# Kernel optimization log

Hardware: AMD Instinct MI355X
Metric: run time of the kernel (lower is better)

The kernel has to match this reference:

```python
import jax, jax.numpy as jnp
from jax import lax

D_MODEL = 1024
BATCH = 8
SEQ = 2048
DEPTH = 1
DEC_BATCH = 16
DEC_SEQ = 2048

GRID_W = 64
N_MEM = 256
MLSTM_HEADS = 4
MLSTM_DH = D_MODEL // 8
MLSTM_W = MLSTM_HEADS * MLSTM_DH
MLSTM_CHUNK = 128
ATTN_DH = 128
ATTN_HEADS = D_MODEL // ATTN_DH
KV_HEADS = 2
ATTN_GROUP = ATTN_HEADS // KV_HEADS
ATTN_W = ATTN_HEADS * ATTN_DH
Q_BLOCK = 128
ROPE_AXIS_DIM = ATTN_DH // 2
ROPE_THETA = 10000.0
MEM_HEADS = 4
MEM_DH = 128
MEM_W = MEM_HEADS * MEM_DH
N_BRANCH = 3
D_FF = ((8 * D_MODEL // 3 + 127) // 128) * 128
CONV_W = 3
DEEPNORM_ALPHA = (2.0 * DEPTH) ** 0.25
DEEPNORM_BETA = (8.0 * DEPTH) ** -0.25
LN_EPS = 1e-5
IN_SPLITS = (MLSTM_W, MLSTM_W, MLSTM_W, MLSTM_W, 4 * MLSTM_HEADS,
             ATTN_W, KV_HEADS * ATTN_DH, KV_HEADS * ATTN_DH, MEM_W, N_BRANCH * D_MODEL)
IN_W = sum(IN_SPLITS)


def layer_norm(x, g, b):
    xf = x.astype(jnp.float32)
    mu = jnp.mean(xf, axis=-1, keepdims=True)
    xc = xf - mu
    var = jnp.mean(xc * xc, axis=-1, keepdims=True)
    return (xc * lax.rsqrt(var + LN_EPS) * g.astype(jnp.float32) + b.astype(jnp.float32)).astype(x.dtype)


def rms_norm(x, g):
    xf = x.astype(jnp.float32)
    return (xf * lax.rsqrt(jnp.mean(xf * xf, axis=-1, keepdims=True) + LN_EPS) * g.astype(jnp.float32)).astype(x.dtype)


def split_cols(x, sizes):
    out, start = [], 0
    for s in sizes:
        out.append(x[..., start:start + s])
        start += s
    return out


def dwconv_centred(x, w, b):
    T = x.shape[1]
    pad = CONV_W // 2
    xp = jnp.pad(x, ((0, 0), (pad, pad), (0, 0)))
    y = xp[:, 0:T] * w[0] + b
    for j in range(1, CONV_W):
        y = y + xp[:, j:j + T] * w[j]
    return y


def mlstm_chunkwise(q, k, v, log_i, log_f):
    B, T, H, dk = q.shape
    L = MLSTM_CHUNK
    NC = T // L

    def chunks(a):
        return jnp.moveaxis(a.reshape(B, NC, L, H, -1), 3, 1)

    q = chunks(q)
    k = chunks(k) * (dk ** -0.5)
    v = chunks(v)
    li = chunks(log_i[..., None])[..., 0]
    lf = chunks(log_f[..., None])[..., 0]
    bl = jnp.cumsum(lf, axis=-1)
    g = bl[..., -1]

    a = g[..., None] - bl + li
    ma = jnp.max(a, axis=-1)
    wa = jnp.exp(a - ma[..., None])
    kv_chunk = jnp.einsum('bhcl,bhcld,bhcle->bhcde', wa, k, v)
    n_chunk = jnp.einsum('bhcl,bhcld->bhcd', wa, k)

    def step(carry, inp):
        C, n, m = carry
        kv_c, n_c, g_c, ma_c = inp
        m_new = jnp.maximum(g_c + m, ma_c)
        sp = jnp.exp(g_c + m - m_new)
        sc = jnp.exp(ma_c - m_new)
        C_new = sp[..., None, None] * C + sc[..., None, None] * kv_c
        n_new = sp[..., None] * n + sc[..., None] * n_c
        return (C_new, n_new, m_new), (C, n, m)

    init = (jnp.zeros((B, H, dk, v.shape[-1]), jnp.float32),
            jnp.zeros((B, H, dk), jnp.float32),
            jnp.zeros((B, H), jnp.float32))
    xs = (jnp.moveaxis(kv_chunk, 2, 0), jnp.moveaxis(n_chunk, 2, 0),
          jnp.moveaxis(g, 2, 0), jnp.moveaxis(ma, 2, 0))
    _, (C_prev, n_prev, m_prev) = lax.scan(step, init, xs)
    C_prev = jnp.moveaxis(C_prev, 0, 2)
    n_prev = jnp.moveaxis(n_prev, 0, 2)
    m_prev = jnp.moveaxis(m_prev, 0, 2)

    D = bl[..., :, None] - bl[..., None, :] + li[..., None, :]
    mask = jnp.tril(jnp.ones((L, L), dtype=bool))
    D = jnp.where(mask, D, -jnp.inf)
    inter_log = bl + m_prev[..., None]
    m_t = jnp.maximum(inter_log, jnp.max(D, axis=-1))
    s = jnp.einsum('bhctd,bhcsd->bhcts', q, k) * jnp.exp(D - m_t[..., None])
    w_inter = jnp.exp(inter_log - m_t)
    num = (jnp.einsum('bhcts,bhcse->bhcte', s, v)
           + w_inter[..., None] * jnp.einsum('bhctd,bhcde->bhcte', q, C_prev))
    den = jnp.sum(s, axis=-1) + w_inter * jnp.einsum('bhctd,bhcd->bhct', q, n_prev)
    h = num / jnp.maximum(jnp.abs(den), jnp.exp(-m_t))[..., None]
    return jnp.moveaxis(h, 1, 3).reshape(B, T, H, -1)


def bidirectional_mlstm(q, k, v, gate_pre):
    B, T, H, _ = q.shape
    gt = gate_pre.reshape(B, T, 4, H)
    h_f = mlstm_chunkwise(q, k, v, gt[:, :, 0], jax.nn.log_sigmoid(gt[:, :, 1]))
    flip = lambda a: a[:, ::-1]
    h_b = flip(mlstm_chunkwise(flip(q), flip(k), flip(v), flip(gt[:, :, 2]),
                               flip(jax.nn.log_sigmoid(gt[:, :, 3]))))
    return h_f + h_b


def head_layer_norm(h, g):
    B, T, H, dv = h.shape
    mu = jnp.mean(h, axis=-1, keepdims=True)
    hc = h - mu
    var = jnp.mean(hc * hc, axis=-1, keepdims=True)
    return (hc * lax.rsqrt(var + LN_EPS)).reshape(B, T, H * dv) * g.astype(jnp.float32)


def axial_rope_angles(T):
    rows = T // GRID_W
    row = jnp.repeat(jnp.arange(rows, dtype=jnp.float32), GRID_W)
    col = jnp.tile(jnp.arange(GRID_W, dtype=jnp.float32), rows)
    inv_freq = ROPE_THETA ** (-jnp.arange(0, ROPE_AXIS_DIM, 2, dtype=jnp.float32) / ROPE_AXIS_DIM)
    return row[:, None] * inv_freq, col[:, None] * inv_freq


def rotate_axis(x, ang):
    cos = jnp.cos(ang)[None, :, None, :]
    sin = jnp.sin(ang)[None, :, None, :]
    half = ROPE_AXIS_DIM // 2
    x1, x2 = x[..., :half], x[..., half:]
    return jnp.concatenate([x1 * cos - x2 * sin, x2 * cos + x1 * sin], axis=-1)


def apply_axial_rope(x, ang_row, ang_col):
    xf = x.astype(jnp.float32)
    out = jnp.concatenate([rotate_axis(xf[..., :ROPE_AXIS_DIM], ang_row),
                           rotate_axis(xf[..., ROPE_AXIS_DIM:], ang_col)], axis=-1)
    return out.astype(x.dtype)


def blocked_attention(q, k, v):
    B, T, Hkv, G, dh = q.shape
    NB = T // Q_BLOCK
    qb = jnp.moveaxis(q.reshape(B, NB, Q_BLOCK, Hkv, G, dh), 1, 0)
    scale = dh ** -0.5

    def one_block(qblk):
        s = jnp.einsum('bqhgd,bkhd->bhgqk', qblk, k).astype(jnp.float32) * scale
        p = jax.nn.softmax(s, axis=-1).astype(v.dtype)
        return jnp.einsum('bhgqk,bkhd->bqhgd', p, v)

    o = lax.map(one_block, qb)
    return jnp.moveaxis(o, 0, 1).reshape(B, T, Hkv * G * dh)


def token_mixing(x, mem, w_in, mlstm_gate_bias, mlstm_conv_w, mlstm_conv_b, mlstm_norm_g,
                 attn_q_norm_g, attn_k_norm_g, w_mem_kv, w_branch_mlstm, w_branch_attn,
                 w_branch_mem, w_out):
    B, T, _ = x.shape
    proj = x @ w_in
    q_m, k_m, v_m, o_m, g_m, q_a, k_a, v_a, q_c, g_br = split_cols(proj, IN_SPLITS)

    qk_m = jax.nn.silu(dwconv_centred(jnp.concatenate([q_m, k_m], axis=-1), mlstm_conv_w, mlstm_conv_b))
    heads_m = lambda a: a.reshape(B, T, MLSTM_HEADS, MLSTM_DH).astype(jnp.float32)
    h_m = bidirectional_mlstm(heads_m(qk_m[..., :MLSTM_W]), heads_m(qk_m[..., MLSTM_W:]), heads_m(v_m),
                              (g_m + mlstm_gate_bias).astype(jnp.float32))
    h_m = head_layer_norm(h_m, mlstm_norm_g).astype(x.dtype) * jax.nn.sigmoid(o_m)

    ang_r, ang_c = axial_rope_angles(T)
    qa = apply_axial_rope(rms_norm(q_a.reshape(B, T, ATTN_HEADS, ATTN_DH), attn_q_norm_g), ang_r, ang_c)
    ka = apply_axial_rope(rms_norm(k_a.reshape(B, T, KV_HEADS, ATTN_DH), attn_k_norm_g), ang_r, ang_c)
    h_a = blocked_attention(qa.reshape(B, T, KV_HEADS, ATTN_GROUP, ATTN_DH), ka,
                            v_a.reshape(B, T, KV_HEADS, ATTN_DH))

    M = mem.shape[1]
    kv_c = mem @ w_mem_kv
    k_c = kv_c[..., :MEM_W].reshape(B, M, MEM_HEADS, MEM_DH)
    v_c = kv_c[..., MEM_W:].reshape(B, M, MEM_HEADS, MEM_DH)
    s_c = jnp.einsum('bthd,bmhd->bhtm', q_c.reshape(B, T, MEM_HEADS, MEM_DH), k_c).astype(jnp.float32) * (MEM_DH ** -0.5)
    p_c = jax.nn.softmax(s_c, axis=-1).astype(v_c.dtype)
    h_c = jnp.einsum('bhtm,bmhd->bthd', p_c, v_c).reshape(B, T, MEM_W)

    gates = jax.nn.sigmoid(g_br.reshape(B, T, N_BRANCH, D_MODEL))
    merged = (gates[:, :, 0] * (h_m @ w_branch_mlstm)
              + gates[:, :, 1] * (h_a @ w_branch_attn)
              + gates[:, :, 2] * (h_c @ w_branch_mem))
    return merged @ w_out


def conv_ffn(x, w_ffn_up, ffn_conv_w, ffn_conv_b, w_ffn_down):
    u = dwconv_centred(x @ w_ffn_up, ffn_conv_w, ffn_conv_b)
    return (jax.nn.gelu(u[..., :D_FF]) * u[..., D_FF:]) @ w_ffn_down


def encoder_trunk(x, mem, ln_in_g, ln_in_b, w_in, mlstm_gate_bias, mlstm_conv_w, mlstm_conv_b,
                  mlstm_norm_g, attn_q_norm_g, attn_k_norm_g, w_mem_kv, w_branch_mlstm,
                  w_branch_attn, w_branch_mem, w_out, ln1_g, ln1_b, w_ffn_up, ffn_conv_w,
                  ffn_conv_b, w_ffn_down, ln2_g, ln2_b):
    x = layer_norm(x, ln_in_g, ln_in_b)
    for l in range(DEPTH):
        mixed = token_mixing(x, mem, w_in[l], mlstm_gate_bias[l], mlstm_conv_w[l], mlstm_conv_b[l],
                             mlstm_norm_g[l], attn_q_norm_g[l], attn_k_norm_g[l], w_mem_kv[l],
                             w_branch_mlstm[l], w_branch_attn[l], w_branch_mem[l], w_out[l])
        x = layer_norm(DEEPNORM_ALPHA * x + mixed, ln1_g[l], ln1_b[l])
        ff = conv_ffn(x, w_ffn_up[l], ffn_conv_w[l], ffn_conv_b[l], w_ffn_down[l])
        x = layer_norm(DEEPNORM_ALPHA * x + ff, ln2_g[l], ln2_b[l])
    return x


def setup_inputs(seed: int = 0) -> dict:
    key = jax.random.key(seed)
    ks = jax.random.split(key, 32)
    f32 = jnp.float32
    nrm = lambda i, shape, scale: jax.random.normal(ks[i], shape, f32) * scale
    fb = jnp.linspace(3.0, 6.0, MLSTM_HEADS, dtype=f32)
    zh = jnp.zeros((MLSTM_HEADS,), f32)
    gate_base = jnp.concatenate([zh, fb, zh, fb])
    return {
        "x_prompt": nrm(0, (BATCH, SEQ, D_MODEL), 1.0),
        "x_sample": nrm(1, (DEC_BATCH, DEC_SEQ, D_MODEL), 1.0),
        "mem_prompt": nrm(2, (BATCH, N_MEM, D_MODEL), 1.0),
        "mem_sample": nrm(3, (DEC_BATCH, N_MEM, D_MODEL), 1.0),
        "ln_in_g": 1.0 + nrm(4, (D_MODEL,), 0.02),
        "ln_in_b": nrm(5, (D_MODEL,), 0.02),
# ... rest of the reference not shown
```

## Files before the change

kernel.hip:

```cpp
#include <hip/hip_runtime.h>
#include <hip/hip_cooperative_groups.h>
#include <cstdio>
#include <cstdint>
namespace cg = cooperative_groups;
#define ENABLE_MIX 1
#define MIX_MLSTM 1
#define MIX_GQA 1
namespace pg8 {
#define PG8_LAS __attribute__((address_space(3)))
typedef unsigned short bf16_t;
typedef short bf16x8 __attribute__((ext_vector_type(8)));
typedef float f32x4 __attribute__((ext_vector_type(4)));
typedef unsigned u32x4 __attribute__((ext_vector_type(4)));
constexpr int BM = 256, BK = 64, HALF = 128, HTB = HALF * BK * 2  , STAGE_BYTES = 8 * HTB, NXCD = 8, WGM = 8;

__host__ __device__ __forceinline__ int lds_byte(int r, int c) { const int st = (r >> 4) * 2 + (c >> 5), rr = r & 15, cc = c & 31, ob = rr * 64 + cc * 2; return st * 1024 + (ob ^ (((ob >> 9) & 1) << 5)); }
__host__ __device__ __forceinline__ void stage_rc(int b, int& R, int& C) { const int st = b / 1024, sb = b % 1024, swz = sb ^ (((sb >> 9) & 1) << 5); R = (st >> 1) * 16 + swz / 64; C = (st & 1) * 32 + (swz % 64) / 2; }
__host__ __device__ __forceinline__ int perm32(int rho) { const int n = rho >> 4, i = rho & 15; return 8 * (i >> 2) + 4 * n + (i & 3); }

struct Unit { int pm, pn; };
struct Gemm { const bf16_t* A; const bf16_t* Bt; int M, N, K; };

struct StaticOrder {
    int nM, nN, nwg, G, c;
// ... 294 lines not shown
    LDS_WAIT(); asm volatile("" ::: "memory");
    const int c = lane & 7;
#pragma unroll
    for (int j = 0; j < 4; ++j) { const int n = (lane >> 3) + 8 * j; const LAS float* s = scr + (8 * c) * 33 + n;
        v4u o; o.x = pk2(s[0 * 33], s[1 * 33]); o.y = pk2(s[2 * 33], s[3 * 33]); o.z = pk2(s[4 * 33], s[5 * 33]); o.w = pk2(s[6 * 33], s[7 * 33]);
        *(GAS v4u*)(WT + (size_t)(n0dst + n) * K + k0 + 8 * c) = o; }
    LDS_WAIT(); asm volatile("" ::: "memory");
}
__device__ __forceinline__ void ln_row(const float* src, const float* g, const float* b, float* of32, bf16_t* obf, float* stats, int lane) {
    const GAS f32x4* xr = (const GAS f32x4*)src + lane;
    f32x4 v[4]; float s = 0.f;
#pragma unroll
    for (int j = 0; j < 4; ++j) { v[j] = xr[64 * j]; s += (v[j].x + v[j].y) + (v[j].z + v[j].w); }
    const float mean = wave_sum(s) * (1.f / DM); float s2 = 0.f;
#pragma unroll
    for (int j = 0; j < 4; ++j) { v[j] = v[j] - mean; s2 += (v[j].x * v[j].x + v[j].y * v[j].y) + (v[j].z * v[j].z + v[j].w * v[j].w); }
    const float rstd = 1.f / sqrtf(wave_sum(s2) * (1.f / DM) + LN_EPS);
    if (stats && lane == 0) { stats[0] = mean; stats[1] = rstd; }
#pragma unroll
    for (int j = 0; j < 4; ++j) { const f32x4 gv = ((const GAS f32x4*)g)[lane + 64 * j], bv = ((const GAS f32x4*)b)[lane + 64 * j];
        const f32x4 o = v[j] * rstd * gv + bv;
        if (of32) ((GAS f32x4*)of32)[lane + 64 * j] = o;
        if (obf) { v2u w; w.x = pk2(o.x, o.y); w.y = pk2(o.z, o.w); ((GAS v2u*)obf)[lane + 64 * j] = w; } }
}
__device__ __forceinline__ float gelu_tanh(float x) {
    const float u = 0.7978845608028654f * (x + 0.044715f * x * x * x);
    const float e = __expf(2.f * u);
    const float th = 1.f - 2.f * __builtin_amdgcn_rcpf(e + 1.f);
    return 0.5f * x * (1.f + th);
}
#define XB_TMO      128
#define XB_XCNT(j)  (256  + 64 * (j))
#define XB_XSUB(j)  (1280 + 64 * (j))
#define XB_XGEN(j)  (2304 + 64 * (j))
#define XB_TOP      3328
#define XB_TOPGEN   3392
#define XCD_BAR_WORDS 3456
#define XB_SPIN_CAP (1u << 18)

__device__ __forceinline__ unsigned xb_ld(unsigned* p)              { return __hip_atomic_load(p, __ATOMIC_RELAXED, __HIP_MEMORY_SCOPE_AGENT); }
__device__ __forceinline__ unsigned xb_add(unsigned* p, unsigned v) { return __hip_atomic_fetch_add(p, v, __ATOMIC_RELAXED, __HIP_MEMORY_SCOPE_AGENT); }
__device__ __forceinline__ unsigned xb_xcc_id() { return (unsigned)__builtin_amdgcn_s_getreg((3 << 11) | 20) & 0xFu; }
#define XB_SPIN(cond, bar) do { unsigned _sp = 0; while (cond) { __builtin_amdgcn_s_sleep(1); \
    if ((++_sp & 255u) == 0u) { if (xb_ld(&(bar)[XB_TMO])) break; if (_sp > XB_SPIN_CAP) { atomicAdd(&(bar)[XB_TMO], 1u); break; } } } } while (0)

struct XcdBarrier {
// ... 220 lines not shown
    const v4u z = {0u, 0u, 0u, 0u};
    const v4u c = *(const GAS v4u*)p;
    const v4u a = (t > 0) ? *(const GAS v4u*)(p - 1024) : z;
    const v4u n = (t < SEQ - 1) ? *(const GAS v4u*)(p + 1024) : z;
#pragma unroll
    for (int q = 0; q < 4; ++q) {
        const float yl = w[0][2 * q] * bflo(a[q]) + w[1][2 * q] * bflo(c[q]) + w[2][2 * q] * bflo(n[q]) + b[2 * q];
        const float yh = w[0][2 * q + 1] * bfhi(a[q]) + w[1][2 * q + 1] * bfhi(c[q]) + w[2][2 * q + 1] * bfhi(n[q]) + b[2 * q + 1];
        o[2 * q] = yl * pg8::sigm(yl); o[2 * q + 1] = yh * pg8::sigm(yh); }
}
__device__ __forceinline__ void ld_convw(const float* cw, const float* cb, int col, float (&w)[3][8], float (&b)[8]) {
#pragma unroll
    for (int j = 0; j < 3; ++j)
#pragma unroll
        for (int e = 0; e < 8; ++e) w[j][e] = cw[j * 1024 + col + e];
#pragma unroll
    for (int e = 0; e < 8; ++e) b[e] = cb[col + e];
}
__device__ __forceinline__ bf16x8 pack8(const float (&o)[8], float s) {
    u32x4 w = {att::cvtpk(o[0] * s, o[1] * s), att::cvtpk(o[2] * s, o[3] * s), att::cvtpk(o[4] * s, o[5] * s), att::cvtpk(o[6] * s, o[7] * s)};
    return *reinterpret_cast<bf16x8*>(&w); }
#define ML_PK(L, H) (bf16x8){L[0], L[1], L[2], L[3], H[0], H[1], H[2], H[3]}

__device__ __forceinline__ void scan_item(const bf16_t* QKM, const bf16_t* VM, const float* GT, const float* cw, const float* cb, bf16_t* CT, float* NP, float* MP,
                                          int b, int h, int dir, char* lds) {
    int tid_ = threadIdx.x; asm volatile("" : "+v"(tid_));
    const int tid = tid_, wid = tid >> 6, lane = tid & 63, hi = lane >> 5;
    float* WA = (float*)(lds + ML_WA); float* SM = (float*)(lds + ML_SM);
#pragma unroll
    for (int cc = 0; cc < 2; ++cc) {
        const int c = 2 * wid + cc, s0 = 128 * c + 2 * lane; const float* gp = GT + (size_t)(b * SEQ + s0) * 16 + 8 * dir + h;
        const float li0 = gp[0], li1 = gp[16], lf0 = logsig(gp[4]), lf1 = logsig(gp[20]);
        const float s = lf0 + lf1, incl = wscan_add(s, lane), bl1 = incl, bl0 = incl - lf1, gtot = __shfl(incl, 63);
        float a0, a1;
        if (dir == 0) { a0 = gtot - bl0 + li0; a1 = gtot - bl1 + li1; } else { a0 = bl0 - lf0 + li0; a1 = bl1 - lf1 + li1; }
        const float ma = wave_max(fmaxf(a0, a1));
        WA[s0] = expf(a0 - ma); WA[s0 + 1] = expf(a1 - ma);
        if (lane == 0) { SM[c] = gtot; SM[16 + c] = ma; }
    }
    __syncthreads();
    if (tid == 0) { float m = 0.f;
        for (int k = 0; k < 16; ++k) { const int c = dir ? 15 - k : k; const float gc = SM[c], ma = SM[16 + c], mn = fmaxf(gc + m, ma);
            SM[64 + c] = m; SM[32 + c] = expf(gc + m - mn); SM[48 + c] = expf(ma - mn); m = mn; } }
    __syncthreads();
    const int a = wid >> 1, dbase = 2 * (wid & 1);
    f32x16 acc0 = {}, acc1 = {}, nacc = {};
    const int sr = tid >> 4, sc = (tid & 15) * 8, vst0 = att::v_st(sr, sc), vst1 = att::v_st(32 + sr, sc);
    const int lbase = (int)(uintptr_t)lds;
    const int vbK = lbase + ML_KT + att::v_rd_base(lane) + a * 512, vbV = lbase + ML_VT + att::v_rd_base(lane) + dbase * 512;
    float w[3][8], bb[8]; ld_convw(cw, cb, 512 + h * 128 + sc, w, bb);
    const bf16x8 ones = {0x3F80, 0x3F80, 0x3F80, 0x3F80, 0x3F80, 0x3F80, 0x3F80, 0x3F80};
    const size_t idx0 = (size_t)((b * 4 + h) * 2 + dir) * 16;
    for (int k = 0; k < 16; ++k) {
        const int c = dir ? 15 - k : k; const size_t idx = idx0 + c;
        { bf16_t* ct = CT + idx * 16384; const int cl = lane & 31;
#pragma unroll
          for (int q = 0; q < 4; ++q) { const int dk = 32 * a + 8 * q + 4 * hi;
              v2u o0; o0.x = att::cvtpk(acc0[4 * q], acc0[4 * q + 1]); o0.y = att::cvtpk(acc0[4 * q + 2], acc0[4 * q + 3]);
              v2u o1; o1.x = att::cvtpk(acc1[4 * q], acc1[4 * q + 1]); o1.y = att::cvtpk(acc1[4 * q + 2], acc1[4 * q + 3]);
              *(GAS v2u*)(ct + (32 * dbase + cl) * 128 + dk) = o0; *(GAS v2u*)(ct + (32 * (dbase + 1) + cl) * 128 + dk) = o1; }
          if (dbase == 0 && cl == 0) {
#pragma unroll
              for (int r = 0; r < 16; ++r) NP[idx * 128 + 32 * a + att::crow(r, hi)] = nacc[r]; }
          if (tid == 0) MP[idx] = SM[64 + c]; }
        { const float sp = SM[32 + c];
#pragma unroll
          for (int r = 0; r < 16; ++r) { acc0[r] *= sp; acc1[r] *= sp; nacc[r] *= sp; } }
        { const float scs = SM[48 + c] * DKS;
#pragma unroll
          for (int tl = 0; tl < 2; ++tl)
#pragma unroll
              for (int hf = 0; hf < 2; ++hf) { const int sl = 64 * tl + 32 * hf + sr, t = 128 * c + sl; const size_t row = (size_t)b * SEQ + t;
                  float o[8]; conv_silu8(QKM + row * 1024 + 512 + h * 128 + sc, t, w, bb, o);
                  *(bf16x8*)(lds + ML_KT + tl * 16384 + (hf ? vst1 : vst0)) = pack8(o, scs * WA[t]);
                  *(bf16x8*)(lds + ML_VT + tl * 16384 + (hf ? vst1 : vst0)) = *(const GAS bf16x8*)(VM + row * 512 + h * 128 + sc); } }
        __syncthreads();
#pragma unroll
        for (int tl = 0; tl < 2; ++tl) {
#define ML_STEP(KS) { const s16x4 kl = att::tr_read<tl_off + (KS) * 4096>(vbK), kh = att::tr_read<tl_off + (KS) * 4096 + 2048>(vbK); \
            const s16x4 v0l = att::tr_read<tl_off + (KS) * 4096>(vbV), v0h = att::tr_read<tl_off + (KS) * 4096 + 2048>(vbV); \
            const s16x4 v1l = att::tr_read<tl_off + 512 + (KS) * 4096>(vbV), v1h = att::tr_read<tl_off + 512 + (KS) * 4096 + 2048>(vbV); \
            asm volatile("s_waitcnt lgkmcnt(0)" ::: "memory"); __builtin_amdgcn_sched_barrier(0); \
            const bf16x8 ka = ML_PK(kl, kh); \
            acc0 = __builtin_amdgcn_mfma_f32_32x32x16_bf16(ka, ML_PK(v0l, v0h), acc0, 0, 0, 0); \
            acc1 = __builtin_amdgcn_mfma_f32_32x32x16_bf16(ka, ML_PK(v1l, v1h), acc1, 0, 0, 0); \
            nacc = __builtin_amdgcn_mfma_f32_32x32x16_bf16(ka, ones, nacc, 0, 0, 0); }
            if (tl == 0) { constexpr int tl_off = 0; ML_STEP(0) ML_STEP(1) ML_STEP(2) ML_STEP(3) }
            else { constexpr int tl_off = 16384; ML_STEP(0) ML_STEP(1) ML_STEP(2) ML_STEP(3) }
#undef ML_STEP
        }
        __syncthreads();
    }
}

__device__ __forceinline__ void out_unit(const bf16_t* QKM, const bf16_t* VM, bf16_t* OM, const float* GT, const float* cw, const float* cb, const float* ng,
                                         const bf16_t* CT, const float* NP, const float* MP, int b, int h, int c, char* lds) {
    int tid_ = threadIdx.x; asm volatile("" : "+v"(tid_));
    const int tid = tid_, wid = tid >> 6, lane = tid & 63, r32 = lane & 31, hi = lane >> 5;
    float* XA = (float*)(lds + M3_X);
    const size_t row0 = (size_t)b * SEQ + 128 * c;
    if (wid < 2) { const int dir = wid; const size_t idx = (size_t)((b * 4 + h) * 2 + dir) * 16 + c; const float mprev = MP[idx];
        const float* gp = GT + (row0 + 2 * lane) * 16 + 8 * dir + h;
        const float li0 = gp[0], li1 = gp[16], lf0 = logsig(gp[4]), lf1 = logsig(gp[20]);
        const float incl = wscan_add(lf0 + lf1, lane), bl1 = incl, bl0 = incl - lf1, gtot = __shfl(incl, 63);
        float x0, x1, a0, a1, p0, p1;
        if (dir == 0) { x0 = bl0; x1 = bl1; a0 = li0 - x0; a1 = li1 - x1;
            const float ps = wscan_max(fmaxf(a0, a1), lane); float ex = __shfl_up(ps, 1); if (lane == 0) ex = -INFINITY; p0 = fmaxf(a0, ex); p1 = fmaxf(a1, p0); }
        else { x0 = gtot - bl0 + lf0; x1 = gtot - bl1 + lf1; a0 = li0 - x0; a1 = li1 - x1;
            const float ps = wrscan_max(fmaxf(a0, a1), lane); float ex = __shfl_down(ps, 1); if (lane == 63) ex = -INFINITY; p1 = fmaxf(a1, ex); p0 = fmaxf(a0, p1); }
        float* X = XA + dir * 128;
        X[2 * lane] = a0; X[2 * lane + 1] = a1; X[256 + 2 * lane] = fmaxf(mprev, p0); X[256 + 2 * lane + 1] = fmaxf(mprev, p1);
        X[512 + 2 * lane] = x0; X[512 + 2 * lane + 1] = x1;
        X[768 + 2 * lane] = NP[idx * 128 + 2 * lane]; X[768 + 2 * lane + 1] = NP[idx * 128 + 2 * lane + 1];
    }
    { const int sr = tid >> 4, sc = (tid & 15) * 8, kc = sc * 2;
      float w[3][8], bb[8]; ld_convw(cw, cb, 512 + h * 128 + sc, w, bb);
      const bf16_t* ctf = CT + ((size_t)((b * 4 + h) * 2 + 0) * 16 + c) * 16384; const bf16_t* ctb = CT + ((size_t)((b * 4 + h) * 2 + 1) * 16 + c) * 16384;
#pragma unroll
// ... 54 lines not shown
#pragma unroll
    for (int r = 0; r < 16; ++r) rinv[r] = wsx[att::crow(r, hi)];
    __syncthreads();
    float* H = (float*)lds;
    if (dir == 1) {
#pragma unroll
        for (int r = 0; r < 16; ++r) { const int t = 32 * (wid & 3) + att::crow(r, hi);
#pragma unroll
            for (int d0 = 0; d0 < 4; ++d0) H[t * 132 + 32 * d0 + r32] = o[d0][r] * rinv[r]; } }
    __syncthreads();
    if (dir == 0) {
#pragma unroll
        for (int r = 0; r < 16; ++r) { const int t = 32 * (wid & 3) + att::crow(r, hi);
#pragma unroll
            for (int d0 = 0; d0 < 4; ++d0) H[t * 132 + 32 * d0 + r32] += o[d0][r] * rinv[r]; } }
    __syncthreads();
    { const int t = tid >> 2, sg = tid & 3; const float* hp = H + t * 132 + 32 * sg; float v[32]; float s = 0.f;
#pragma unroll
      for (int e = 0; e < 32; ++e) { v[e] = hp[e]; s += v[e]; }
      s += __shfl_xor(s, 1); s += __shfl_xor(s, 2); const float mean = s * (1.f / 128.f); float q = 0.f;
#pragma unroll
      for (int e = 0; e < 32; ++e) { v[e] -= mean; q += v[e] * v[e]; }
      q += __shfl_xor(q, 1); q += __shfl_xor(q, 2); const float rstd = 1.f / sqrtf(q * (1.f / 128.f) + LN_EPS);
      bf16_t* op = OM + (row0 + t) * 512 + h * 128 + 32 * sg; const float* gp = ng + h * 128 + 32 * sg;
#pragma unroll
      for (int e8 = 0; e8 < 4; ++e8) { const v4u sw = *(const GAS v4u*)(op + 8 * e8);
          const float sg8[8] = {bflo(sw.x), bfhi(sw.x), bflo(sw.y), bfhi(sw.y), bflo(sw.z), bfhi(sw.z), bflo(sw.w), bfhi(sw.w)}; float ov[8];
#pragma unroll
          for (int e = 0; e < 8; ++e) ov[e] = v[8 * e8 + e] * rstd * gp[8 * e8 + e] * sg8[e];
          v4u r; r.x = pk2(ov[0], ov[1]); r.y = pk2(ov[2], ov[3]); r.z = pk2(ov[4], ov[5]); r.w = pk2(ov[6], ov[7]);
          *(GAS v4u*)(op + 8 * e8) = r; } }
    __syncthreads();
}
}
#define REPEAT_1(...) __VA_ARGS__
#define REPEAT_2(...) __VA_ARGS__ __VA_ARGS__
#define REPEAT_X(n, ...) REPEAT_##n(__VA_ARGS__)
#define REPEAT(n, ...) REPEAT_X(n, __VA_ARGS__)
#ifndef REP_P1
#define REP_P1 1
#endif
#ifndef REP_SCAN
#define REP_SCAN 1
#endif
#ifndef REP_P4
#define REP_P4 1
#endif
#ifndef REP_P5
#define REP_P5 1
#endif
#ifndef REP_P6
#define REP_P6 1
#endif
#ifndef REP_CONV
#define REP_CONV 1
#endif
#ifndef MIX_MLSTM
#define MIX_MLSTM 0
#endif
#ifndef MIX_GQA
#define MIX_GQA 0
// ... 35 lines not shown
#pragma unroll
            for (int k = 0; k < 2; ++k) { const int e = 2 * e2 + k; const float cs = cssn[2 * k], sn = cssn[2 * k + 1];
                const float xe = x[e] * rs * gp[8 * j + e];
                const float other = __shfl_xor(xe, 4);
                o[e] = second ? (xe * cs + other * sn) : (xe * cs - other * sn); } }
        v4u r; r.x = pk2(o[0], o[1]); r.y = pk2(o[2], o[3]); r.z = pk2(o[4], o[5]); r.w = pk2(o[6], o[7]);
        *(GAS v4u*)ptr = r;
    }
}

__device__ __forceinline__ void mixer_phases(const Args& a, unsigned char* lds_raw, int g, const XcdBarrier& grid, int tid, int bx, int G) {
    LAS unsigned char* lds = (LAS unsigned char*)lds_raw;
    const int lane = tid & 63, wave = __builtin_amdgcn_readfirstlane(tid >> 6);
    unsigned char* ws = a.ws;
    bf16_t* XN = (bf16_t*)(ws + WS_XN);
    {
        pg8::Gemm gm{XN, (const bf16_t*)(ws + WS_WIN), MG, NIN, DM}; pg8::StaticOrder S; S.init(MG, NIN, G, bx);
        pg8::EpiInProj E{(bf16_t*)(ws + WS_QKM), (bf16_t*)(ws + WS_VM), (bf16_t*)(ws + WS_OM), (bf16_t*)(ws + WS_QA), (bf16_t*)(ws + WS_KA), (bf16_t*)(ws + WS_VA), (bf16_t*)(ws + WS_QC), (bf16_t*)(ws + WS_GBR)};
        REPEAT(REP_P1, pg8::gemm_phase<pg8::EpiInProj, pg8::StaticOrder, true, true>(lds, gm, S, E);)
        for (int t = bx; t < MG / 256; t += G) gates_unit(XN, (const bf16_t*)(ws + WS_WG), a.in[7], (float*)(ws + WS_GT), t, wave, lane);
    }
    xcd_barrier(grid);
    {
        const int c = bx >= 192 ? bx - 192 : 1 << 20;
        pg8::Gemm gm{(const bf16_t*)(ws + WS_MEMB) + (size_t)g * MEMR * DM, (const bf16_t*)(ws + WS_WMEM), MEMR, 1024, DM}; pg8::StaticOrder S; S.init(MEMR, 1024, 64, c);
        pg8::EpiSplit E{(bf16_t*)(ws + WS_KC), 512, 512, (WS_VC - WS_KC) / 2};
        pg8::gemm_phase<pg8::EpiSplit, pg8::StaticOrder, true, true>(lds, gm, S, E);
#if MIX_MLSTM
        REPEAT(REP_SCAN, if (bx < 64) ml::scan_item((const bf16_t*)(ws + WS_QKM), (const bf16_t*)(ws + WS_VM), (const float*)(ws + WS_GT), a.in[8], a.in[9],
                                    (bf16_t*)(ws + WS_CT), (float*)(ws + WS_NP), (float*)(ws + WS_NP) + 1024 * 128, bx >> 3, (bx >> 1) & 3, bx & 1, (char*)lds_raw);)
#endif
#if MIX_GQA
        qk_norm_rope((bf16_t*)(ws + WS_QA), (bf16_t*)(ws + WS_KA), a.in[11], a.in[12], (const float*)(ws + WS_ROPE), bx * NTHR + tid, G * NTHR);
#endif
    }
    xcd_barrier(grid);
    {
#if MIX_GQA
        { const int vcu = (G % 8 == 0) ? (bx % 8) * (G / 8) + bx / 8 : bx;
          for (int u = vcu; u < BG * 8 * 8; u += G) {
            const int b = u >> 6, h = (u >> 3) & 7, qb = u & 7;
            att::bf16* Q = (att::bf16*)(ws + WS_QA) + (size_t)(b * SEQ + qb * 256) * 1024 + h * 128;
            const att::bf16* K = (const att::bf16*)(ws + WS_KA) + (size_t)(b * SEQ) * 256 + (h >> 2) * 128;
            const att::bf16* V = (const att::bf16*)(ws + WS_VA) + (size_t)(b * SEQ) * 256 + (h >> 2) * 128;
            att::attn_dense_body<1024, 256>(Q, K, V, Q, SEQ, (char*)lds_raw);
          } }
#endif
#if MIX_MLSTM
        for (int u = bx; u < BG * 4 * 16; u += G)
            ml::out_unit((const bf16_t*)(ws + WS_QKM), (const bf16_t*)(ws + WS_VM), (bf16_t*)(ws + WS_OM), (const float*)(ws + WS_GT), a.in[8], a.in[9], a.in[10],
                         (const bf16_t*)(ws + WS_CT), (const float*)(ws + WS_NP), (const float*)(ws + WS_NP) + 1024 * 128, u >> 6, (u >> 4) & 3, u & 15, (char*)lds_raw);
#endif
        for (int u = bx; u < BG * 4 * 8; u += G) {
            const int b = u >> 5, h = (u >> 3) & 3, qb = u & 7;
            att::bf16* Q = (att::bf16*)(ws + WS_QC) + (size_t)(b * SEQ + qb * 256) * 512 + h * 128;
            const att::bf16* K = (const att::bf16*)(ws + WS_KC) + (size_t)(b * NMEM) * 512 + h * 128;
            const att::bf16* V = (const att::bf16*)(ws + WS_VC) + (size_t)(b * NMEM) * 512 + h * 128;
            att::attn_dense_body<512, 512>(Q, K, V, Q, NMEM, (char*)lds_raw);
        }
    }
    xcd_barrier(grid);
    {
        pg8::StaticOrder S; S.init(MG, DM, G, bx);
        {
        float* SCR = (float*)(ws + WS_SCR); bf16_t* MERGED = (bf16_t*)(ws + WS_MERGED); const bf16_t* GBR = (const bf16_t*)(ws + WS_GBR);
#if MIX_MLSTM
        { pg8::Gemm gm{(const bf16_t*)(ws + WS_OM), (const bf16_t*)(ws + WS_WBM), MG, DM, 512}; pg8::EpiMerge<0> E{GBR, 0, SCR, MERGED};
          pg8::gemm_phase<pg8::EpiMerge<0>, pg8::StaticOrder, true, true>(lds, gm, S, E); }
#endif
#if MIX_GQA
        { pg8::Gemm gm{(const bf16_t*)(ws + WS_QA), (const bf16_t*)(ws + WS_WBA), MG, DM, 1024}; pg8::EpiMerge<MIX_MLSTM ? 1 : 0> E{GBR, 1024, SCR, MERGED};
          pg8::gemm_phase<pg8::EpiMerge<MIX_MLSTM ? 1 : 0>, pg8::StaticOrder, true, true>(lds, gm, S, E); }
#endif
// ... 74 lines not shown
#define ENABLE_MIX 0
#endif
__global__ void __launch_bounds__(NTHR, 2) mega_fwd(Args a) {
    extern __shared__ __attribute__((aligned(16))) unsigned char lds_raw[];
    LAS unsigned char* lds = (LAS unsigned char*)lds_raw;
    cg::grid_group grid = cg::this_grid();
    const int G = gridDim.x, NGW = G * NWAVES, ngt = G * NTHR;
    {
        const int tid = threadIdx.x, lane = tid & 63, wave = __builtin_amdgcn_readfirstlane(tid >> 6), bx = blockIdx.x;
        p0_weights(a, lds, bx * NWAVES + wave, NGW, wave, lane, bx * NTHR + tid, ngt);
    }
    unsigned* barw = (unsigned*)(a.ws + WS_CTL);
    if (blockIdx.x == 0) { for (int i = threadIdx.x; i < XCD_BAR_WORDS; i += NTHR) __hip_atomic_store(barw + i, 0u, __ATOMIC_RELAXED, __HIP_MEMORY_SCOPE_AGENT); }
    if (threadIdx.x < 2) ((volatile LAS unsigned*)(lds + BAR_LDS_OFF))[threadIdx.x] = 0u;
    XcdBarrier bar; bar.bar = barw; bar.x = xb_xcc_id(); bar.st = (volatile LAS unsigned*)(lds + BAR_LDS_OFF);
    for (int g = 0; g < NGRP; ++g) {
        int tid_ = threadIdx.x, bx_ = blockIdx.x; asm volatile("" : "+v"(tid_), "+s"(bx_));
        const int tid = tid_, bx = bx_, lane = tid & 63, wave = __builtin_amdgcn_readfirstlane(tid >> 6);
        const int gw = bx * NWAVES + wave, gtid = bx * NTHR + tid;
        unsigned char* ws = a.ws;
        bf16_t* XN = (bf16_t*)(ws + WS_XN); float* STATS = (float*)(ws + WS_STATS);
        const float* xg = (g == 0) ? a.in[0] : a.in[1] + (size_t)(g - 1) * MG * DM;
        float* outg = a.out + (size_t)g * MG * DM;
        for (int m = gw; m < MG; m += NGW) ln_row(xg + (size_t)m * DM, a.in[4], a.in[5], nullptr, XN + (size_t)m * DM, STATS + 2 * m, lane);
        if (g == 0) { __syncthreads(); grid.sync(); if (threadIdx.x == 0) (void)xb_add(&barw[XB_XCNT(bar.x)], 1u); }
        else xcd_barrier(bar);
#if ENABLE_MIX
        mixer_phases(a, lds_raw, g, bar, tid, bx, G);
#endif
        {
#if ENABLE_MIX
            pg8::Gemm gm{(const bf16_t*)(ws + WS_MERGED), (const bf16_t*)(ws + WS_WOUT), MG, DM, DM}; pg8::StaticOrder S; S.init(MG, DM, G, bx);
            pg8::EpiWout E{xg, STATS, a.in[4], a.in[5], outg, ALPHA};
            REPEAT(REP_P5, pg8::gemm_phase<pg8::EpiWout, pg8::StaticOrder, true, true>(lds, gm, S, E);)
#else
            for (int i = gtid; i < MG * DM / 4; i += ngt) { const int row = i >> 8, c4 = i & 255; const f32x4 xv = ((const GAS f32x4*)xg)[i];
                const f32x4 gv = ((const GAS f32x4*)a.in[4])[c4], bv = ((const GAS f32x4*)a.in[5])[c4];
                ((GAS f32x4*)outg)[i] = ((xv - STATS[2 * row]) * STATS[2 * row + 1] * gv + bv) * ALPHA; }
#endif
        }
        xcd_barrier(bar);
        for (int m = gw; m < MG; m += NGW) ln_row(outg + (size_t)m * DM, a.in[18], a.in[19], outg + (size_t)m * DM, XN + (size_t)m * DM, nullptr, lane);
        xcd_barrier(bar);
        {
            pg8::Gemm gm{XN, (const bf16_t*)(ws + WS_WUP), MG, NUP, DM}; pg8::StaticOrder S; S.init(MG, NUP, G, bx);
            pg8::EpiUp E{(bf16_t*)(ws + WS_U1), (bf16_t*)(ws + WS_U2), DFF};
            REPEAT(REP_P6, pg8::gemm_phase<pg8::EpiUp, pg8::StaticOrder, true, true>(lds, gm, S, E);)
        }
        xcd_barrier(bar);
        REPEAT(REP_CONV, conv_pass((const bf16_t*)(ws + WS_U1), (const bf16_t*)(ws + WS_U2), (bf16_t*)(ws + WS_HID), a.in[21], a.in[22], gtid, ngt);)
        xcd_barrier(bar);
        {
            pg8::Gemm gm{(const bf16_t*)(ws + WS_HID), (const bf16_t*)(ws + WS_WDN), MG, DM, DFF}; pg8::StaticOrder S; S.init(MG, DM, G, bx);
            pg8::EpiResF32 E{outg, DM, ALPHA};
            pg8::gemm_phase<pg8::EpiResF32, pg8::StaticOrder, true, true>(lds, gm, S, E);
        }
        xcd_barrier(bar);
        for (int m = gw; m < MG; m += NGW) ln_row(outg + (size_t)m * DM, a.in[24], a.in[25], outg + (size_t)m * DM, nullptr, nullptr, lane);
    }
}

extern "C" void kernel_launch(void* const* d_in, const int* in_sizes, int n_in, void* d_out, int out_size, void* d_ws, size_t ws_size, hipStream_t stream) {
    static int grid = 0;
    if (grid == 0) {
        if (n_in != 26 || ws_size < WS_END || out_size != 3 * MG * DM) { fprintf(stderr, "kernel_launch: unexpected shapes: n_in %d out %d ws %zu (need %zu)\n", n_in, out_size, ws_size, (size_t)WS_END); grid = -1; return; }
        int dev = 0, cus = 0, per_cu = 0;
        if (hipGetDevice(&dev) != hipSuccess || hipDeviceGetAttribute(&cus, hipDeviceAttributeMultiprocessorCount, dev) != hipSuccess) { grid = -1; return; }
        if (hipFuncSetAttribute((const void*)mega_fwd, hipFuncAttributeMaxDynamicSharedMemorySize, LDS_BYTES) != hipSuccess) { fprintf(stderr, "kernel_launch: hipFuncSetAttribute failed\n"); grid = -1; return; }
        if (hipOccupancyMaxActiveBlocksPerMultiprocessor(&per_cu, (const void*)mega_fwd, NTHR, LDS_BYTES) != hipSuccess || per_cu < 1) { fprintf(stderr, "kernel_launch: occupancy query failed (%d)\n", per_cu); per_cu = 1; }
        (void)hipGetLastError();
        grid = cus;
    }
    if (grid < 0) return;
    Args a{};
    for (int i = 0; i < 26; ++i) a.in[i] = (const float*)d_in[i];
    a.out = (float*)d_out; a.ws = (unsigned char*)d_ws;
    void* args[] = {&a};
    hipError_t e = hipLaunchCooperativeKernel((const void*)mega_fwd, dim3(grid), dim3(NTHR), args, LDS_BYTES, stream);
    if (e != hipSuccess) fprintf(stderr, "kernel_launch: cooperative launch failed: %s (grid %d)\n", hipGetErrorString(e), grid);
}
```

Measured before the change: 4.029 ms.

## Split mLSTM scan across key-dim halves with register prefetch; two-row LayerNorm

The mLSTM chunk scan now runs on 128 blocks instead of 64, each handling one half of the key dimension. Each block keeps one accumulator per wave and prefetches the next chunk's K/V rows into registers while the current chunk's outer products run. This trades duplicated gate and prefix work for more parallelism and overlap of global loads with MFMA. LayerNorm rows are now processed two per wave to raise memory-level parallelism, and the memory-KV GEMM is shifted to start at block 128 so it does not collide with the wider scan. The out_unit signature gains separate input and output pointers, plus an optional repeat path.

```diff
diff --git a/kernel.hip b/kernel.hip
--- a/kernel.hip
+++ b/kernel.hip
@@ -340,6 +340,31 @@
         const f32x4 o = v[j] * rstd * gv + bv;
         if (of32) ((GAS f32x4*)of32)[lane + 64 * j] = o;
         if (obf) { v2u w; w.x = pk2(o.x, o.y); w.y = pk2(o.z, o.w); ((GAS v2u*)obf)[lane + 64 * j] = w; } }
+}
+__device__ __forceinline__ void ln_row2(const float* src, const float* g, const float* b, float* of32, bf16_t* obf, float* stats, int lane) {
+    const GAS f32x4* xr = (const GAS f32x4*)src + lane;
+    f32x4 v[2][4]; float s[2] = {0.f, 0.f};
+#pragma unroll
+    for (int r = 0; r < 2; ++r)
+#pragma unroll
+        for (int j = 0; j < 4; ++j) v[r][j] = xr[256 * r + 64 * j];
+#pragma unroll
+    for (int r = 0; r < 2; ++r)
+#pragma unroll
+        for (int j = 0; j < 4; ++j) s[r] += (v[r][j].x + v[r][j].y) + (v[r][j].z + v[r][j].w);
+    const float mean0 = wave_sum(s[0]) * (1.f / DM), mean1 = wave_sum(s[1]) * (1.f / DM); float q[2] = {0.f, 0.f};
+#pragma unroll
+    for (int j = 0; j < 4; ++j) { v[0][j] = v[0][j] - mean0; v[1][j] = v[1][j] - mean1;
+        q[0] += (v[0][j].x * v[0][j].x + v[0][j].y * v[0][j].y) + (v[0][j].z * v[0][j].z + v[0][j].w * v[0][j].w);
+        q[1] += (v[1][j].x * v[1][j].x + v[1][j].y * v[1][j].y) + (v[1][j].z * v[1][j].z + v[1][j].w * v[1][j].w); }
+    const float rstd0 = 1.f / sqrtf(wave_sum(q[0]) * (1.f / DM) + LN_EPS), rstd1 = 1.f / sqrtf(wave_sum(q[1]) * (1.f / DM) + LN_EPS);
+    if (stats && lane == 0) { stats[0] = mean0; stats[1] = rstd0; stats[2] = mean1; stats[3] = rstd1; }
+#pragma unroll
+    for (int j = 0; j < 4; ++j) { const f32x4 gv = ((const GAS f32x4*)g)[lane + 64 * j], bv = ((const GAS f32x4*)b)[lane + 64 * j];
+        const f32x4 o0 = v[0][j] * rstd0 * gv + bv, o1 = v[1][j] * rstd1 * gv + bv;
+        if (of32) { ((GAS f32x4*)of32)[lane + 64 * j] = o0; ((GAS f32x4*)of32)[256 + lane + 64 * j] = o1; }
+        if (obf) { v2u w0, w1; w0.x = pk2(o0.x, o0.y); w0.y = pk2(o0.z, o0.w); w1.x = pk2(o1.x, o1.y); w1.y = pk2(o1.z, o1.w);
+            ((GAS v2u*)obf)[lane + 64 * j] = w0; ((GAS v2u*)obf)[256 + lane + 64 * j] = w1; } }
 }
 __device__ __forceinline__ float gelu_tanh(float x) {
     const float u = 0.7978845608028654f * (x + 0.044715f * x * x * x);
@@ -606,8 +631,15 @@
     return *reinterpret_cast<bf16x8*>(&w); }
 #define ML_PK(L, H) (bf16x8){L[0], L[1], L[2], L[3], H[0], H[1], H[2], H[3]}
 
+__device__ __forceinline__ void conv_silu8r(const v4u a, const v4u c, const v4u n, const float (&w)[3][8], const float (&b)[8], float (&o)[8]) {
+#pragma unroll
+    for (int q = 0; q < 4; ++q) {
+        const float yl = w[0][2 * q] * bflo(a[q]) + w[1][2 * q] * bflo(c[q]) + w[2][2 * q] * bflo(n[q]) + b[2 * q];
+        const float yh = w[0][2 * q + 1] * bfhi(a[q]) + w[1][2 * q + 1] * bfhi(c[q]) + w[2][2 * q + 1] * bfhi(n[q]) + b[2 * q + 1];
+        o[2 * q] = yl * pg8::sigm(yl); o[2 * q + 1] = yh * pg8::sigm(yh); }
+}
 __device__ __forceinline__ void scan_item(const bf16_t* QKM, const bf16_t* VM, const float* GT, const float* cw, const float* cb, bf16_t* CT, float* NP, float* MP,
-                                          int b, int h, int dir, char* lds) {
+                                          int b, int h, int dir, int dkh, char* lds) {
     int tid_ = threadIdx.x; asm volatile("" : "+v"(tid_));
     const int tid = tid_, wid = tid >> 6, lane = tid & 63, hi = lane >> 5;
     float* WA = (float*)(lds + ML_WA); float* SM = (float*)(lds + ML_SM);
@@ -627,57 +659,57 @@
         for (int k = 0; k < 16; ++k) { const int c = dir ? 15 - k : k; const float gc = SM[c], ma = SM[16 + c], mn = fmaxf(gc + m, ma);
             SM[64 + c] = m; SM[32 + c] = expf(gc + m - mn); SM[48 + c] = expf(ma - mn); m = mn; } }
     __syncthreads();
-    const int a = wid >> 1, dbase = 2 * (wid & 1);
-    f32x16 acc0 = {}, acc1 = {}, nacc = {};
+    const int al = wid >> 2, d = wid & 3;
+    f32x16 acc = {}, nacc = {};
     const int sr = tid >> 4, sc = (tid & 15) * 8, vst0 = att::v_st(sr, sc), vst1 = att::v_st(32 + sr, sc);
+    const int ktok = tid >> 3, kcol = (tid & 7) * 8, kst = att::v_st(ktok, kcol);
     const int lbase = (int)(uintptr_t)lds;
-    const int vbK = lbase + ML_KT + att::v_rd_base(lane) + a * 512, vbV = lbase + ML_VT + att::v_rd_base(lane) + dbase * 512;
-    float w[3][8], bb[8]; ld_convw(cw, cb, 512 + h * 128 + sc, w, bb);
+    const int vbK = lbase + ML_KT + att::v_rd_base(lane) + al * 512, vbV = lbase + ML_VT + att::v_rd_base(lane) + d * 512;
+    float w[3][8], bb[8]; ld_convw(cw, cb, 512 + h * 128 + dkh * 64 + kcol, w, bb);
     const bf16x8 ones = {0x3F80, 0x3F80, 0x3F80, 0x3F80, 0x3F80, 0x3F80, 0x3F80, 0x3F80};
     const size_t idx0 = (size_t)((b * 4 + h) * 2 + dir) * 16;
+    const bf16_t* kbase = QKM + (size_t)b * SEQ * 1024 + 512 + h * 128 + dkh * 64 + kcol; const bf16_t* vbase = VM + (size_t)b * SEQ * 512 + h * 128 + sc;
+    v4u kr[2][3]; bf16x8 vr[4]; const v4u z4 = {0u, 0u, 0u, 0u};
+#define ML_LOADCHUNK(C) do { _Pragma("unroll") for (int i = 0; i < 2; ++i) { const int t = 128 * (C) + 64 * i + ktok; const bf16_t* p = kbase + (size_t)t * 1024; \
+        kr[i][1] = *(const GAS v4u*)p; kr[i][0] = (t > 0) ? *(const GAS v4u*)(p - 1024) : z4; kr[i][2] = (t < SEQ - 1) ? *(const GAS v4u*)(p + 1024) : z4; } \
+      _Pragma("unroll") for (int i = 0; i < 4; ++i) vr[i] = *(const GAS bf16x8*)(vbase + (size_t)(128 * (C) + 32 * i + sr) * 512); } while (0)
+    ML_LOADCHUNK(dir ? 15 : 0);
     for (int k = 0; k < 16; ++k) {
         const int c = dir ? 15 - k : k; const size_t idx = idx0 + c;
+        { const float scs = SM[48 + c] * DKS;
+#pragma unroll
+          for (int i = 0; i < 2; ++i) { float o[8]; conv_silu8r(kr[i][0], kr[i][1], kr[i][2], w, bb, o);
+              *(bf16x8*)(lds + ML_KT + i * 16384 + kst) = pack8(o, scs * WA[128 * c + 64 * i + ktok]); }
+#pragma unroll
+          for (int i = 0; i < 4; ++i) *(bf16x8*)(lds + ML_VT + (i >> 1) * 16384 + ((i & 1) ? vst1 : vst0)) = vr[i]; }
+        if (k < 15) { const int cn = dir ? 14 - k : k + 1; ML_LOADCHUNK(cn); }
         { bf16_t* ct = CT + idx * 16384; const int cl = lane & 31;
 #pragma unroll
-          for (int q = 0; q < 4; ++q) { const int dk = 32 * a + 8 * q + 4 * hi;
-              v2u o0; o0.x = att::cvtpk(acc0[4 * q], acc0[4 * q + 1]); o0.y = att::cvtpk(acc0[4 * q + 2], acc0[4 * q + 3]);
-              v2u o1; o1.x = att::cvtpk(acc1[4 * q], acc1[4 * q + 1]); o1.y = att::cvtpk(acc1[4 * q + 2], acc1[4 * q + 3]);
-              *(GAS v2u*)(ct + (32 * dbase + cl) * 128 + dk) = o0; *(GAS v2u*)(ct + (32 * (dbase + 1) + cl) * 128 + dk) = o1; }
-          if (dbase == 0 && cl == 0) {
-#pragma unroll
-              for (int r = 0; r < 16; ++r) NP[idx * 128 + 32 * a + att::crow(r, hi)] = nacc[r]; }
-          if (tid == 0) MP[idx] = SM[64 + c]; }
-        { const float sp = SM[32 + c];
-#pragma unroll
-          for (int r = 0; r < 16; ++r) { acc0[r] *= sp; acc1[r] *= sp; nacc[r] *= sp; } }
-        { const float scs = SM[48 + c] * DKS;
-#pragma unroll
-          for (int tl = 0; tl < 2; ++tl)
-#pragma unroll
-              for (int hf = 0; hf < 2; ++hf) { const int sl = 64 * tl + 32 * hf + sr, t = 128 * c + sl; const size_t row = (size_t)b * SEQ + t;
-                  float o[8]; conv_silu8(QKM + row * 1024 + 512 + h * 128 + sc, t, w, bb, o);
-                  *(bf16x8*)(lds + ML_KT + tl * 16384 + (hf ? vst1 : vst0)) = pack8(o, scs * WA[t]);
-                  *(bf16x8*)(lds + ML_VT + tl * 16384 + (hf ? vst1 : vst0)) = *(const GAS bf16x8*)(VM + row * 512 + h * 128 + sc); } }
+          for (int q = 0; q < 4; ++q) { const int dk = 64 * dkh + 32 * al + 8 * q + 4 * hi;
+              v2u o0; o0.x = att::cvtpk(acc[4 * q], acc[4 * q + 1]); o0.y = att::cvtpk(acc[4 * q + 2], acc[4 * q + 3]);
+              *(GAS v2u*)(ct + (32 * d + cl) * 128 + dk) = o0; }
+          if (d == 0 && cl == 0) {
+#pragma unroll
+              for (int r = 0; r < 16; ++r) NP[idx * 128 + 64 * dkh + 32 * al + att::crow(r, hi)] = nacc[r]; }
+          if (tid == 0 && dkh == 0) MP[idx] = SM[64 + c];
+          const float sp = SM[32 + c];
+#pragma unroll
+          for (int r = 0; r < 16; ++r) { acc[r] *= sp; nacc[r] *= sp; } }
         __syncthreads();
-#pragma unroll
-        for (int tl = 0; tl < 2; ++tl) {
-#define ML_STEP(KS) { const s16x4 kl = att::tr_read<tl_off + (KS) * 4096>(vbK), kh = att::tr_read<tl_off + (KS) * 4096 + 2048>(vbK); \
-            const s16x4 v0l = att::tr_read<tl_off + (KS) * 4096>(vbV), v0h = att::tr_read<tl_off + (KS) * 4096 + 2048>(vbV); \
-            const s16x4 v1l = att::tr_read<tl_off + 512 + (KS) * 4096>(vbV), v1h = att::tr_read<tl_off + 512 + (KS) * 4096 + 2048>(vbV); \
+#define ML_STEP(OFF) { const s16x4 kl = att::tr_read<(OFF)>(vbK), kh = att::tr_read<(OFF) + 2048>(vbK); \
+            const s16x4 vl = att::tr_read<(OFF)>(vbV), vh = att::tr_read<(OFF) + 2048>(vbV); \
             asm volatile("s_waitcnt lgkmcnt(0)" ::: "memory"); __builtin_amdgcn_sched_barrier(0); \
             const bf16x8 ka = ML_PK(kl, kh); \
-            acc0 = __builtin_amdgcn_mfma_f32_32x32x16_bf16(ka, ML_PK(v0l, v0h), acc0, 0, 0, 0); \
-            acc1 = __builtin_amdgcn_mfma_f32_32x32x16_bf16(ka, ML_PK(v1l, v1h), acc1, 0, 0, 0); \
+            acc = __builtin_amdgcn_mfma_f32_32x32x16_bf16(ka, ML_PK(vl, vh), acc, 0, 0, 0); \
             nacc = __builtin_amdgcn_mfma_f32_32x32x16_bf16(ka, ones, nacc, 0, 0, 0); }
-            if (tl == 0) { constexpr int tl_off = 0; ML_STEP(0) ML_STEP(1) ML_STEP(2) ML_STEP(3) }
-            else { constexpr int tl_off = 16384; ML_STEP(0) ML_STEP(1) ML_STEP(2) ML_STEP(3) }
+        ML_STEP(0) ML_STEP(4096) ML_STEP(8192) ML_STEP(12288) ML_STEP(16384) ML_STEP(16384 + 4096) ML_STEP(16384 + 8192) ML_STEP(16384 + 12288)
 #undef ML_STEP
-        }
         __syncthreads();
     }
-}
-
-__device__ __forceinline__ void out_unit(const bf16_t* QKM, const bf16_t* VM, bf16_t* OM, const float* GT, const float* cw, const float* cb, const float* ng,
+#undef ML_LOADCHUNK
+}
+
+__device__ __forceinline__ void out_unit(const bf16_t* QKM, const bf16_t* VM, const bf16_t* OM, bf16_t* HM, const float* GT, const float* cw, const float* cb, const float* ng,
                                          const bf16_t* CT, const float* NP, const float* MP, int b, int h, int c, char* lds) {
     int tid_ = threadIdx.x; asm volatile("" : "+v"(tid_));
     const int tid = tid_, wid = tid >> 6, lane = tid & 63, r32 = lane & 31, hi = lane >> 5;
@@ -778,21 +810,24 @@
 #pragma unroll
       for (int e = 0; e < 32; ++e) { v[e] -= mean; q += v[e] * v[e]; }
       q += __shfl_xor(q, 1); q += __shfl_xor(q, 2); const float rstd = 1.f / sqrtf(q * (1.f / 128.f) + LN_EPS);
-      bf16_t* op = OM + (row0 + t) * 512 + h * 128 + 32 * sg; const float* gp = ng + h * 128 + 32 * sg;
+      const bf16_t* op = OM + (row0 + t) * 512 + h * 128 + 32 * sg; bf16_t* hp2 = HM + (row0 + t) * 512 + h * 128 + 32 * sg; const float* gp = ng + h * 128 + 32 * sg;
 #pragma unroll
       for (int e8 = 0; e8 < 4; ++e8) { const v4u sw = *(const GAS v4u*)(op + 8 * e8);
           const float sg8[8] = {bflo(sw.x), bfhi(sw.x), bflo(sw.y), bfhi(sw.y), bflo(sw.z), bfhi(sw.z), bflo(sw.w), bfhi(sw.w)}; float ov[8];
 #pragma unroll
           for (int e = 0; e < 8; ++e) ov[e] = v[8 * e8 + e] * rstd * gp[8 * e8 + e] * sg8[e];
           v4u r; r.x = pk2(ov[0], ov[1]); r.y = pk2(ov[2], ov[3]); r.z = pk2(ov[4], ov[5]); r.w = pk2(ov[6], ov[7]);
-          *(GAS v4u*)(op + 8 * e8) = r; } }
+          *(GAS v4u*)(hp2 + 8 * e8) = r; } }
     __syncthreads();
 }
 }
 #define REPEAT_1(...) __VA_ARGS__
-#define REPEAT_2(...) __VA_ARGS__ __VA_ARGS__
+#define REPEAT_2(...) __VA_ARGS__ __syncthreads(); __builtin_amdgcn_sched_barrier(0); asm volatile("s_nop 0" ::: "memory"); __VA_ARGS__
 #define REPEAT_X(n, ...) REPEAT_##n(__VA_ARGS__)
 #define REPEAT(n, ...) REPEAT_X(n, __VA_ARGS__)
+#ifndef REP_OUT
+#define REP_OUT 1
+#endif
 #ifndef REP_P1
 #define REP_P1 1
 #endif
@@ -874,13 +909,13 @@
     }
     xcd_barrier(grid);
     {
-        const int c = bx >= 192 ? bx - 192 : 1 << 20;
+        const int c = bx >= 128 ? bx - 128 : 1 << 20;
         pg8::Gemm gm{(const bf16_t*)(ws + WS_MEMB) + (size_t)g * MEMR * DM, (const bf16_t*)(ws + WS_WMEM), MEMR, 1024, DM}; pg8::StaticOrder S; S.init(MEMR, 1024, 64, c);
         pg8::EpiSplit E{(bf16_t*)(ws + WS_KC), 512, 512, (WS_VC - WS_KC) / 2};
         pg8::gemm_phase<pg8::EpiSplit, pg8::StaticOrder, true, true>(lds, gm, S, E);
 #if MIX_MLSTM
-        REPEAT(REP_SCAN, if (bx < 64) ml::scan_item((const bf16_t*)(ws + WS_QKM), (const bf16_t*)(ws + WS_VM), (const float*)(ws + WS_GT), a.in[8], a.in[9],
-                                    (bf16_t*)(ws + WS_CT), (float*)(ws + WS_NP), (float*)(ws + WS_NP) + 1024 * 128, bx >> 3, (bx >> 1) & 3, bx & 1, (char*)lds_raw);)
+        REPEAT(REP_SCAN, if (bx < 128) ml::scan_item((const bf16_t*)(ws + WS_QKM), (const bf16_t*)(ws + WS_VM), (const float*)(ws + WS_GT), a.in[8], a.in[9],
+                                    (bf16_t*)(ws + WS_CT), (float*)(ws + WS_NP), (float*)(ws + WS_NP) + 1024 * 128, bx >> 4, (bx >> 2) & 3, (bx >> 1) & 1, bx & 1, (char*)lds_raw);)
 #endif
 #if MIX_GQA
         qk_norm_rope((bf16_t*)(ws + WS_QA), (bf16_t*)(ws + WS_KA), a.in[11], a.in[12], (const float*)(ws + WS_ROPE), bx * NTHR + tid, G * NTHR);
@@ -899,8 +934,13 @@
           } }
 #endif
 #if MIX_MLSTM
+#if REP_OUT > 1
         for (int u = bx; u < BG * 4 * 16; u += G)
-            ml::out_unit((const bf16_t*)(ws + WS_QKM), (const bf16_t*)(ws + WS_VM), (bf16_t*)(ws + WS_OM), (const float*)(ws + WS_GT), a.in[8], a.in[9], a.in[10],
+            ml::out_unit((const bf16_t*)(ws + WS_QKM), (const bf16_t*)(ws + WS_VM), (const bf16_t*)(ws + WS_OM), (bf16_t*)(ws + WS_SCR), (const float*)(ws + WS_GT), a.in[8], a.in[9], a.in[10],
+                         (const bf16_t*)(ws + WS_CT), (const float*)(ws + WS_NP), (const float*)(ws + WS_NP) + 1024 * 128, u >> 6, (u >> 4) & 3, u & 15, (char*)lds_raw);
+#endif
+        for (int u = bx; u < BG * 4 * 16; u += G)
+            ml::out_unit((const bf16_t*)(ws + WS_QKM), (const bf16_t*)(ws + WS_VM), (const bf16_t*)(ws + WS_OM), (bf16_t*)(ws + WS_OM), (const float*)(ws + WS_GT), a.in[8], a.in[9], a.in[10],
                          (const bf16_t*)(ws + WS_CT), (const float*)(ws + WS_NP), (const float*)(ws + WS_NP) + 1024 * 128, u >> 6, (u >> 4) & 3, u & 15, (char*)lds_raw);
 #endif
         for (int u = bx; u < BG * 4 * 8; u += G) {
@@ -1021,7 +1061,7 @@
         bf16_t* XN = (bf16_t*)(ws + WS_XN); float* STATS = (float*)(ws + WS_STATS);
         const float* xg = (g == 0) ? a.in[0] : a.in[1] + (size_t)(g - 1) * MG * DM;
         float* outg = a.out + (size_t)g * MG * DM;
-        for (int m = gw; m < MG; m += NGW) ln_row(xg + (size_t)m * DM, a.in[4], a.in[5], nullptr, XN + (size_t)m * DM, STATS + 2 * m, lane);
+        for (int m = 2 * gw; m < MG; m += 2 * NGW) ln_row2(xg + (size_t)m * DM, a.in[4], a.in[5], nullptr, XN + (size_t)m * DM, STATS + 2 * m, lane);
         if (g == 0) { __syncthreads(); grid.sync(); if (threadIdx.x == 0) (void)xb_add(&barw[XB_XCNT(bar.x)], 1u); }
         else xcd_barrier(bar);
 #if ENABLE_MIX
@@ -1039,7 +1079,7 @@
 #endif
         }
         xcd_barrier(bar);
-        for (int m = gw; m < MG; m += NGW) ln_row(outg + (size_t)m * DM, a.in[18], a.in[19], outg + (size_t)m * DM, XN + (size_t)m * DM, nullptr, lane);
+        for (int m = 2 * gw; m < MG; m += 2 * NGW) ln_row2(outg + (size_t)m * DM, a.in[18], a.in[19], outg + (size_t)m * DM, XN + (size_t)m * DM, nullptr, lane);
         xcd_barrier(bar);
         {
             pg8::Gemm gm{XN, (const bf16_t*)(ws + WS_WUP), MG, NUP, DM}; pg8::StaticOrder S; S.init(MG, NUP, G, bx);
@@ -1055,7 +1095,7 @@
             pg8::gemm_phase<pg8::EpiResF32, pg8::StaticOrder, true, true>(lds, gm, S, E);
         }
         xcd_barrier(bar);
-        for (int m = gw; m < MG; m += NGW) ln_row(outg + (size_t)m * DM, a.in[24], a.in[25], outg + (size_t)m * DM, nullptr, nullptr, lane);
+        for (int m = 2 * gw; m < MG; m += 2 * NGW) ln_row2(outg + (size_t)m * DM, a.in[24], a.in[25], outg + (size_t)m * DM, nullptr, nullptr, lane);
     }
 }
 
```

After: 3.793 ms. 1.06x faster.
